# Kernel optimization log

Measured on AMD Instinct MI355X. Metric: run time of the kernel, lower is better.

Reference implementation:

```python
"""Hybrid decoder layer: parallel Griffin-style gated merge of two causal token mixers.

x (BATCH, SEQ, D_MODEL) -> pre-RMSNorm -> ONE combined input projection whose columns
are partitioned into [q | k | v | attn SiLU gate | ssm input u | ssm SiLU gate z |
merge-gate logits (2 x D_MODEL)].
  Branch A: sliding-window (128) grouped-query attention, NoPE, per-head QK RMSNorm,
            learned per-head attention sinks, banded 128-blocks; output * SiLU(gate).
  Branch B: S5-style diagonal complex SSM (groups of 16 channels sharing one 64-dim
            complex diagonal state, ZOH, per-group step), associative scan over positions,
            y = Re(C s) + D u, then GELU + GLU; output * SiLU(z).
Each branch is projected to D_MODEL, merged with per-channel sigmoid gates computed
from the normalised input, then one output projection and the residual add.
Output: (BATCH, SEQ, D_MODEL).
"""
import math
import jax, jax.numpy as jnp
from jax import lax
import numpy as np

D_MODEL = 2048
BATCH = 2
SEQ = 4096
DEPTH = 1

HEAD_DIM = 64
N_Q_HEADS = D_MODEL // 128
N_KV_HEADS = 4
Q_PER_KV = N_Q_HEADS // N_KV_HEADS
ATTN_W = N_Q_HEADS * HEAD_DIM
KV_W = N_KV_HEADS * HEAD_DIM
WINDOW = 128
BLOCK = 128
SSM_W = D_MODEL // 2
GROUP = 16
N_GROUPS = SSM_W // GROUP
STATE = 64
IN_SIZES = (ATTN_W, KV_W, KV_W, ATTN_W, SSM_W, SSM_W, D_MODEL, D_MODEL)
IN_W = sum(IN_SIZES)
NORM_EPS = 1e-6


def rms_norm(x, w):
    xf = x.astype(jnp.float32)
    y = xf * lax.rsqrt(jnp.mean(xf * xf, axis=-1, keepdims=True) + NORM_EPS)
    return (y * w.astype(jnp.float32)).astype(x.dtype)


def sliding_window_attention(q, k, v, sinks):
    b, l = q.shape[0], q.shape[1]
    nb = l // BLOCK
    qb = q.reshape(b, nb, BLOCK, N_KV_HEADS, Q_PER_KV, HEAD_DIM)
    kb = k.reshape(b, nb, BLOCK, N_KV_HEADS, HEAD_DIM)
    vb = v.reshape(b, nb, BLOCK, N_KV_HEADS, HEAD_DIM)
    k_prev = jnp.concatenate([jnp.zeros_like(kb[:, :1]), kb[:, :-1]], axis=1)
    v_prev = jnp.concatenate([jnp.zeros_like(vb[:, :1]), vb[:, :-1]], axis=1)
    kk = jnp.concatenate([k_prev, kb], axis=2)
    vv = jnp.concatenate([v_prev, vb], axis=2)
    scale = 1.0 / math.sqrt(HEAD_DIM)
    scores = jnp.einsum('bnqgrd,bnsgd->bngrqs', qb, kk).astype(jnp.float32) * scale
    q_loc = jnp.arange(BLOCK)[:, None] + BLOCK
    k_loc = jnp.arange(2 * BLOCK)[None, :]
    diff = q_loc - k_loc
    k_abs = (jnp.arange(nb)[:, None, None] - 1) * BLOCK + k_loc[None]
    valid = (diff >= 0)[None] & (diff < WINDOW)[None] & (k_abs >= 0)
    scores = jnp.where(valid[None, :, None, None], scores, -1e30)
    sink = jnp.broadcast_to(
        sinks.astype(jnp.float32).reshape(1, 1, N_KV_HEADS, Q_PER_KV, 1, 1),
        scores.shape[:-1] + (1,))
    probs = jax.nn.softmax(jnp.concatenate([scores, sink], axis=-1), axis=-1)[..., :-1]
    out = jnp.einsum('bngrqs,bnsgd->bnqgrd', probs.astype(v.dtype), vv)
    return out.reshape(b, l, ATTN_W)


def s5_ssm(u, A_re, A_im, log_dt, B_re, B_im, C_re, C_im, D_skip):
    dt = jnp.exp(log_dt)[:, None]
    mag = jnp.exp(dt * A_re)
    ab_re = mag * jnp.cos(dt * A_im)
    ab_im = mag * jnp.sin(dt * A_im)
    num_re = ab_re - 1.0
    num_im = ab_im
    den = A_re * A_re + A_im * A_im
    cf_re = (num_re * A_re + num_im * A_im) / den
    cf_im = (num_im * A_re - num_re * A_im) / den
    bu_re = jnp.einsum('blgh,gph->blgp', u, B_re)
    bu_im = jnp.einsum('blgh,gph->blgp', u, B_im)
    b_re = cf_re * bu_re - cf_im * bu_im
    b_im = cf_re * bu_im + cf_im * bu_re
    a_re = jnp.broadcast_to(ab_re, b_re.shape)
    a_im = jnp.broadcast_to(ab_im, b_im.shape)

    def combine(e1, e2):
        a1r, a1i, b1r, b1i = e1
        a2r, a2i, b2r, b2i = e2
        return (a2r * a1r - a2i * a1i,
                a2r * a1i + a2i * a1r,
                a2r * b1r - a2i * b1i + b2r,
                a2r * b1i + a2i * b1r + b2i)

    _, _, s_re, s_im = lax.associative_scan(combine, (a_re, a_im, b_re, b_im), axis=1)
    y = (jnp.einsum('blgp,ghp->blgh', s_re, C_re)
         - jnp.einsum('blgp,ghp->blgh', s_im, C_im)
         + D_skip * u)
    return y


def setup_inputs(seed: int = 0) -> dict:
    key = jax.random.key(seed)
    ks = jax.random.split(key, 20)
    f32 = jnp.float32
    n = jnp.arange(STATE, dtype=f32)
    x = jax.random.normal(ks[0], (BATCH, SEQ, D_MODEL), f32)
    norm_w = 1.0 + 0.02 * jax.random.normal(ks[1], (D_MODEL,), f32)
    w_in = jax.random.normal(ks[2], (D_MODEL, IN_W), f32) * D_MODEL ** -0.5
    q_norm_w = 1.0 + 0.02 * jax.random.normal(ks[3], (HEAD_DIM,), f32)
    k_norm_w = 1.0 + 0.02 * jax.random.normal(ks[4], (HEAD_DIM,), f32)
    sinks = jax.random.normal(ks[5], (N_Q_HEADS,), f32)
    w_attn_proj = jax.random.normal(ks[6], (ATTN_W, D_MODEL), f32) * ATTN_W ** -0.5
    A_re = -0.5 + 0.01 * jax.random.normal(ks[7], (N_GROUPS, STATE), f32)
    A_im = math.pi * n[None, :] + 0.01 * jax.random.normal(ks[8], (N_GROUPS, STATE), f32)
    log_dt = jax.random.uniform(ks[9], (N_GROUPS,), f32, math.log(1e-3), math.log(1e-1))
    b_scale = (2.0 * GROUP) ** -0.5
    B_re = jax.random.normal(ks[10], (N_GROUPS, STATE, GROUP), f32) * b_scale
    B_im = jax.random.normal(ks[11], (N_GROUPS, STATE, GROUP), f32) * b_scale
    c_scale = (2.0 * STATE) ** -0.5
    C_re = jax.random.normal(ks[12], (N_GROUPS, GROUP, STATE), f32) * c_scale
    C_im = jax.random.normal(ks[13], (N_GROUPS, GROUP, STATE), f32) * c_scale
    D_skip = jax.random.normal(ks[14], (N_GROUPS, GROUP), f32)
    w_glu = jax.random.normal(ks[15], (SSM_W, 2 * SSM_W), f32) * SSM_W ** -0.5
    b_glu = 0.01 * jax.random.normal(ks[16], (2 * SSM_W,), f32)
    w_ssm_proj = jax.random.normal(ks[17], (SSM_W, D_MODEL), f32) * SSM_W ** -0.5
    w_out = jax.random.normal(ks[18], (D_MODEL, D_MODEL), f32) * D_MODEL ** -0.5
    return {"x": x, "norm_w": norm_w, "w_in": w_in, "q_norm_w": q_norm_w,
            "k_norm_w": k_norm_w, "sinks": sinks, "w_attn_proj": w_attn_proj,
            "A_re": A_re, "A_im": A_im, "log_dt": log_dt, "B_re": B_re, "B_im": B_im,
            "C_re": C_re, "C_im": C_im, "D_skip": D_skip, "w_glu": w_glu,
            "b_glu": b_glu, "w_ssm_proj": w_ssm_proj, "w_out": w_out}


def reference(x, norm_w, w_in, q_norm_w, k_norm_w, sinks, w_attn_proj, A_re, A_im,
              log_dt, B_re, B_im, C_re, C_im, D_skip, w_glu, b_glu, w_ssm_proj, w_out):
    b, l, _ = x.shape
    split_pts = list(np.cumsum(IN_SIZES)[:-1])
    f32 = jnp.float32
    for _layer in range(DEPTH):
        h = rms_norm(x, norm_w)
        proj = h @ w_in
        q, k, v, a_gate, u, z, g_a, g_s = jnp.split(proj, split_pts, axis=-1)
        q = rms_norm(q.reshape(b, l, N_Q_HEADS, HEAD_DIM), q_norm_w)
        k = rms_norm(k.reshape(b, l, N_KV_HEADS, HEAD_DIM), k_norm_w)
        v = v.reshape(b, l, N_KV_HEADS, HEAD_DIM)
        attn = sliding_window_attention(q, k, v, sinks)
        y_a = (attn * jax.nn.silu(a_gate)) @ w_attn_proj
        u_g = u.reshape(b, l, N_GROUPS, GROUP).astype(f32)
        y_ssm = s5_ssm(u_g, A_re.astype(f32), A_im.astype(f32), log_dt.astype(f32),
                       B_re.astype(f32), B_im.astype(f32), C_re.astype(f32),
                       C_im.astype(f32), D_skip.astype(f32))
        y_ssm = jax.nn.gelu(y_ssm.reshape(b, l, SSM_W)).astype(x.dtype)
        glu_a, glu_b = jnp.split(y_ssm @ w_glu + b_glu, 2, axis=-1)
        y_s = (glu_a * jax.nn.sigmoid(glu_b) * jax.nn.silu(z)) @ w_ssm_proj
        merged = jax.nn.sigmoid(g_a) * y_a + jax.nn.sigmoid(g_s) * y_s
        x = x + merged @ w_out
    return x
```

## Files before the change

### kernel.hip

```cpp
#include <hip/hip_runtime.h>
#include <hip/hip_cooperative_groups.h>
#include <cstdio>
#include <cstdint>
namespace cg = cooperative_groups;
namespace pg8 {
#define PG8_LAS __attribute__((address_space(3)))
typedef unsigned short bf16_t;
typedef short bf16x8 __attribute__((ext_vector_type(8)));
typedef float f32x4 __attribute__((ext_vector_type(4)));
typedef unsigned u32x4 __attribute__((ext_vector_type(4)));
constexpr int BM = 256, BK = 64, HALF = 128, HTB = HALF * BK * 2  , STAGE_BYTES = 8 * HTB, NXCD = 8, WGM = 8;

__host__ __device__ __forceinline__ int lds_byte(int r, int c) { const int st = (r >> 4) * 2 + (c >> 5), rr = r & 15, cc = c & 31, ob = rr * 64 + cc * 2; return st * 1024 + (ob ^ (((ob >> 9) & 1) << 5)); }
__host__ __device__ __forceinline__ void stage_rc(int b, int& R, int& C) { const int st = b / 1024, sb = b % 1024, swz = sb ^ (((sb >> 9) & 1) << 5); R = (st >> 1) * 16 + swz / 64; C = (st & 1) * 32 + (swz % 64) / 2; }
__host__ __device__ __forceinline__ int perm32(int rho) { const int n = rho >> 4, i = rho & 15; return 8 * (i >> 2) + 4 * n + (i & 3); }

struct Unit { int pm, pn; };
struct Gemm { const bf16_t* A; const bf16_t* Bt; int M, N, K; };

struct StaticOrder {
    int nM, nN, nwg, G, c;
    __host__ __device__ void init(int M, int N, int G_, int c_) { nM = M / BM; nN = N / BM; nwg = nM * nN; G = G_; c = c_; }
    __host__ __device__ bool next(int i, Unit& u) const {
        const long L = (long)i * G + c; if (L >= nwg) return false;
// ... 159 lines not shown
struct EpiProj {
    static constexpr bool PERM = true, AFTER_DRAIN = false;
    bf16_t* O;
    __device__ __forceinline__ void operator()(const f32x4 (&acc)[2][2][4][2], const Unit& u, int wr, int wc, int fr, int fq) const {
        const int pn = u.pn;
        const int act = (pn >= 18) ? 2 : (((pn >= 6 && pn < 10) || (pn >= 14 && pn < 18)) ? 1 : 0);
        const int row0 = u.pm * BM + wr * 64 + fr, col0 = pn * BM + wc * 32 + 8 * fq;
#pragma unroll
        for (int ai = 0; ai < 2; ++ai)
#pragma unroll
            for (int m = 0; m < 4; ++m) { bf16_t* rowp = O + (size_t)(row0 + ai * HALF + m * 16) * INW + col0;
#pragma unroll
                for (int bj = 0; bj < 2; ++bj) { f32x4 v0 = acc[ai][bj][m][0], v1 = acc[ai][bj][m][1];
                    if (act == 1) {
#pragma unroll
                        for (int i = 0; i < 4; ++i) { v0[i] = fsilu(v0[i]); v1[i] = fsilu(v1[i]); } }
                    else if (act == 2) {
#pragma unroll
                        for (int i = 0; i < 4; ++i) { v0[i] = fsigmoid(v0[i]); v1[i] = fsigmoid(v1[i]); } }
                    u32x4 w; w.x = cvt_pk_bf16(v0[0], v0[1]); w.y = cvt_pk_bf16(v0[2], v0[3]); w.z = cvt_pk_bf16(v1[0], v1[1]); w.w = cvt_pk_bf16(v1[2], v1[3]);
                    *(u32x4*)(rowp + bj * HALF) = w; } }
    }
};
struct EpiYa {
    static constexpr bool PERM = true, AFTER_DRAIN = false;
    const bf16_t* P; bf16_t* Mg;
    __device__ __forceinline__ void operator()(const f32x4 (&acc)[2][2][4][2], const Unit& u, int wr, int wc, int fr, int fq) const {
        const int row0 = u.pm * BM + wr * 64 + fr, col0 = u.pn * BM + wc * 32 + 8 * fq;
#pragma unroll
        for (int ai = 0; ai < 2; ++ai)
#pragma unroll
            for (int m = 0; m < 4; ++m) { const size_t r = (size_t)(row0 + ai * HALF + m * 16);
#pragma unroll
                for (int bj = 0; bj < 2; ++bj) { const f32x4 v0 = acc[ai][bj][m][0], v1 = acc[ai][bj][m][1];
                    const u32x4 g = *(const u32x4*)(P + r * INW + C_GA + col0 + bj * HALF);
                    u32x4 w; w.x = cvt_pk_bf16(v0[0] * bflo(g.x), v0[1] * bfhi(g.x)); w.y = cvt_pk_bf16(v0[2] * bflo(g.y), v0[3] * bfhi(g.y));
                    w.z = cvt_pk_bf16(v1[0] * bflo(g.z), v1[1] * bfhi(g.z)); w.w = cvt_pk_bf16(v1[2] * bflo(g.w), v1[3] * bfhi(g.w));
                    *(u32x4*)(Mg + r * DM + col0 + bj * HALF) = w; } }
    }
};
struct EpiGlu {
    static constexpr bool PERM = true, AFTER_DRAIN = false;
    const bf16_t* P; bf16_t* T; const float* bias;
    __device__ __forceinline__ void operator()(const f32x4 (&acc)[2][2][4][2], const Unit& u, int wr, int wc, int fr, int fq) const {
        const int row0 = u.pm * BM + wr * 64 + fr, col0 = u.pn * HALF + wc * 32 + 8 * fq;
        const f32x4 ba0 = *(const f32x4*)(bias + col0), ba1 = *(const f32x4*)(bias + col0 + 4);
        const f32x4 bb0 = *(const f32x4*)(bias + 1024 + col0), bb1 = *(const f32x4*)(bias + 1024 + col0 + 4);
#pragma unroll
        for (int ai = 0; ai < 2; ++ai)
#pragma unroll
            for (int m = 0; m < 4; ++m) { const size_t r = (size_t)(row0 + ai * HALF + m * 16);
                const f32x4 a0 = acc[ai][0][m][0] + ba0, a1 = acc[ai][0][m][1] + ba1, b0 = acc[ai][1][m][0] + bb0, b1 = acc[ai][1][m][1] + bb1;
                const u32x4 z = *(const u32x4*)(P + r * INW + C_Z + col0);
                u32x4 w;
                w.x = cvt_pk_bf16(a0[0] * fsigmoid(b0[0]) * bflo(z.x), a0[1] * fsigmoid(b0[1]) * bfhi(z.x));
                w.y = cvt_pk_bf16(a0[2] * fsigmoid(b0[2]) * bflo(z.y), a0[3] * fsigmoid(b0[3]) * bfhi(z.y));
                w.z = cvt_pk_bf16(a1[0] * fsigmoid(b1[0]) * bflo(z.z), a1[1] * fsigmoid(b1[1]) * bfhi(z.z));
                w.w = cvt_pk_bf16(a1[2] * fsigmoid(b1[2]) * bflo(z.w), a1[3] * fsigmoid(b1[3]) * bfhi(z.w));
                *(u32x4*)(T + r * 1024 + col0) = w; }
    }
};
struct EpiYs {
    static constexpr bool PERM = true, AFTER_DRAIN = false;
    const bf16_t* P; bf16_t* Mg;
    __device__ __forceinline__ void operator()(const f32x4 (&acc)[2][2][4][2], const Unit& u, int wr, int wc, int fr, int fq) const {
        const int row0 = u.pm * BM + wr * 64 + fr, col0 = u.pn * BM + wc * 32 + 8 * fq;
#pragma unroll
        for (int ai = 0; ai < 2; ++ai)
#pragma unroll
            for (int m = 0; m < 4; ++m) { const size_t r = (size_t)(row0 + ai * HALF + m * 16);
#pragma unroll
                for (int bj = 0; bj < 2; ++bj) { const f32x4 v0 = acc[ai][bj][m][0], v1 = acc[ai][bj][m][1];
                    const u32x4 g = *(const u32x4*)(P + r * INW + C_GS + col0 + bj * HALF);
                    const u32x4 p = *(const u32x4*)(Mg + r * DM + col0 + bj * HALF);
                    u32x4 w; w.x = cvt_pk_bf16(bflo(p.x) + v0[0] * bflo(g.x), bfhi(p.x) + v0[1] * bfhi(g.x)); w.y = cvt_pk_bf16(bflo(p.y) + v0[2] * bflo(g.y), bfhi(p.y) + v0[3] * bfhi(g.y));
                    w.z = cvt_pk_bf16(bflo(p.z) + v1[0] * bflo(g.z), bfhi(p.z) + v1[1] * bfhi(g.z)); w.w = cvt_pk_bf16(bflo(p.w) + v1[2] * bflo(g.w), bfhi(p.w) + v1[3] * bfhi(g.w));
                    *(u32x4*)(Mg + r * DM + col0 + bj * HALF) = w; } }
    }
};
struct EpiOut {
    static constexpr bool PERM = true, AFTER_DRAIN = false;
    const float* X; float* O;
    __device__ __forceinline__ void operator()(const f32x4 (&acc)[2][2][4][2], const Unit& u, int wr, int wc, int fr, int fq) const {
        const int row0 = u.pm * BM + wr * 64 + fr, col0 = u.pn * BM + wc * 32 + 8 * fq;
#pragma unroll
        for (int ai = 0; ai < 2; ++ai)
#pragma unroll
            for (int m = 0; m < 4; ++m) { const size_t off = (size_t)(row0 + ai * HALF + m * 16) * DM + col0;
#pragma unroll
                for (int bj = 0; bj < 2; ++bj) {
                    const f32x4 x0 = *(const f32x4*)(X + off + bj * HALF), x1 = *(const f32x4*)(X + off + bj * HALF + 4);
                    *(f32x4*)(O + off + bj * HALF) = x0 + acc[ai][bj][m][0]; *(f32x4*)(O + off + bj * HALF + 4) = x1 + acc[ai][bj][m][1]; } }
    }
};
}

__device__ __forceinline__ float wave_sum(float v) {
#pragma unroll
    for (int o = 1; o < 64; o <<= 1) v += __shfl_xor(v, o);
    return v;
}
__device__ __forceinline__ void p0_transpose_item(const float* W, int K, int N, bf16_t* WT, bool glu, LAS float* scr, int item, int lane) {
    const int nblk = N / 32, kb = item / nblk, nb = item % nblk, k0 = 64 * kb, n0 = 32 * nb;
#pragma unroll 8
    for (int i = 0; i < 32; ++i) { const int kk = 2 * i + (lane >> 5); scr[kk * 33 + (lane & 31)] = W[(size_t)(k0 + kk) * N + n0 + (lane & 31)]; }
    asm volatile("s_waitcnt lgkmcnt(0)" ::: "memory");
    int d0 = n0;
    if (glu) d0 = (n0 < 1024) ? (256 * (n0 >> 7) + (n0 & 127)) : (256 * ((n0 - 1024) >> 7) + 128 + (n0 & 127));
    const int c = lane & 7;
#pragma unroll
    for (int j = 0; j < 4; ++j) { const int n = (lane >> 3) + 8 * j; const LAS float* s = scr + (8 * c) * 33 + n;
        u32x4 o; o.x = pk2(s[0 * 33], s[1 * 33]); o.y = pk2(s[2 * 33], s[3 * 33]); o.z = pk2(s[4 * 33], s[5 * 33]); o.w = pk2(s[6 * 33], s[7 * 33]);
        *(u32x4*)(WT + (size_t)(d0 + n) * K + k0 + 8 * c) = o; }
    asm volatile("s_waitcnt lgkmcnt(0)" ::: "memory");
}

struct Args { const float* in[19]; float* out; unsigned char* ws; int ph_lo, ph_hi; };

__device__ __forceinline__ void p0_prologue(const Args& a, LAS unsigned char* lds, int wave, int lane) {
    LAS float* scr = (LAS float*)(lds + wave * 16384);
    const int gw = blockIdx.x * 8 + wave, NGW = gridDim.x * 8;
    constexpr int I_IN = (DM / 64) * (INW / 32), I_A = (1024 / 64) * (2048 / 32), I_O = (2048 / 64) * (2048 / 32);
    constexpr int NITEMS = I_IN + 3 * I_A + I_O;
    unsigned char* ws = a.ws;
    for (int it = gw; it < NITEMS; it += NGW) {
        int r = it;
        if (r < I_IN) { p0_transpose_item(a.in[2], DM, INW, (bf16_t*)(ws + WS_WIN), false, scr, r, lane); continue; } r -= I_IN;
        if (r < I_A) { p0_transpose_item(a.in[6], 1024, 2048, (bf16_t*)(ws + WS_WATTN), false, scr, r, lane); continue; } r -= I_A;
        if (r < I_A) { p0_transpose_item(a.in[15], 1024, 2048, (bf16_t*)(ws + WS_WGLU), true, scr, r, lane); continue; } r -= I_A;
        if (r < I_A) { p0_transpose_item(a.in[17], 1024, 2048, (bf16_t*)(ws + WS_WSSM), false, scr, r, lane); continue; } r -= I_A;
        p0_transpose_item(a.in[18], 2048, 2048, (bf16_t*)(ws + WS_WOUT), false, scr, r, lane);
    }
    const float* x = a.in[0]; const float* nw = a.in[1]; bf16_t* H = (bf16_t*)(ws + WS_H);
    f32x4 wv[8];
#pragma unroll
    for (int j = 0; j < 8; ++j) wv[j] = *((const f32x4*)nw + lane + 64 * j);
    for (int m = gw; m < MTOK; m += NGW) {
        const f32x4* xr = (const f32x4*)(x + (size_t)m * DM) + lane;
        f32x4 v[8]; float s = 0.f;
#pragma unroll
        for (int j = 0; j < 8; ++j) { v[j] = xr[64 * j]; s += (v[j].x * v[j].x + v[j].y * v[j].y) + (v[j].z * v[j].z + v[j].w * v[j].w); }
        const float rstd = rsqrtf(wave_sum(s) * (1.f / DM) + 1e-6f);
        u32x2* o8 = (u32x2*)(H + (size_t)m * DM) + lane;
#pragma unroll
        for (int j = 0; j < 8; ++j) { u32x2 o; o.x = pk2(v[j].x * rstd * wv[j].x, v[j].y * rstd * wv[j].y); o.y = pk2(v[j].z * rstd * wv[j].z, v[j].w * rstd * wv[j].w); o8[64 * j] = o; }
    }
}

constexpr int KL_STRIDE = 144, VT_STRIDE = 528, KL_BYTES = 256 * KL_STRIDE;
__device__ __forceinline__ void attn_unit(LAS unsigned char* lds, const bf16_t* P, bf16_t* AttnG, const float* qw, const float* kw, const float* sinks, int b, int blk, int g, int tid) {
    const int lane = tid & 63, w = tid >> 6, fr = lane & 15, fq = lane >> 4;
    const long base = (long)b * SEQ + (long)blk * 128;
    LAS unsigned char* Kl = lds; LAS unsigned char* Vt = lds + KL_BYTES;
    {
        const int c = tid & 7;
        const f32x4 kw0 = *(const f32x4*)(kw + 8 * c), kw1 = *(const f32x4*)(kw + 8 * c + 4);
#pragma unroll
        for (int i = 0; i < 4; ++i) { const int key = (tid >> 3) + 64 * i; const long row = base - 128 + key;
            u32x4 raw = (u32x4){0u, 0u, 0u, 0u};
            if (blk > 0 || key >= 128) raw = *(const u32x4*)(P + (size_t)row * INW + C_K + g * 64 + 8 * c);
            float f[8] = {bflo(raw.x), bfhi(raw.x), bflo(raw.y), bfhi(raw.y), bflo(raw.z), bfhi(raw.z), bflo(raw.w), bfhi(raw.w)};
            float ss = 0.f;
#pragma unroll
            for (int e = 0; e < 8; ++e) ss += f[e] * f[e];
            ss += __shfl_xor(ss, 1); ss += __shfl_xor(ss, 2); ss += __shfl_xor(ss, 4);
            const float rstd = rsqrtf(ss * (1.f / 64.f) + 1e-6f);
            u32x4 o; o.x = pk2(f[0] * rstd * kw0[0], f[1] * rstd * kw0[1]); o.y = pk2(f[2] * rstd * kw0[2], f[3] * rstd * kw0[3]);
            o.z = pk2(f[4] * rstd * kw1[0], f[5] * rstd * kw1[1]); o.w = pk2(f[6] * rstd * kw1[2], f[7] * rstd * kw1[3]);
            *(LAS u32x4*)(Kl + key * KL_STRIDE + c * 16) = o; }
    }
    {
#pragma unroll
        for (int i = 0; i < 4; ++i) { const int key = lane + 64 * i; const long row = base - 128 + key;
            u32x4 raw = (u32x4){0u, 0u, 0u, 0u};
            if (blk > 0 || key >= 128) raw = *(const u32x4*)(P + (size_t)row * INW + C_V + g * 64 + 8 * w);
            LAS unsigned short* vp = (LAS unsigned short*)(Vt + (8 * w) * VT_STRIDE + key * 2);
            vp[0 * (VT_STRIDE / 2)] = (unsigned short)(raw.x & 0xffffu); vp[1 * (VT_STRIDE / 2)] = (unsigned short)(raw.x >> 16);
            vp[2 * (VT_STRIDE / 2)] = (unsigned short)(raw.y & 0xffffu); vp[3 * (VT_STRIDE / 2)] = (unsigned short)(raw.y >> 16);
            vp[4 * (VT_STRIDE / 2)] = (unsigned short)(raw.z & 0xffffu); vp[5 * (VT_STRIDE / 2)] = (unsigned short)(raw.z >> 16);
            vp[6 * (VT_STRIDE / 2)] = (unsigned short)(raw.w & 0xffffu); vp[7 * (VT_STRIDE / 2)] = (unsigned short)(raw.w >> 16); }
    }
    __syncthreads();
    const long tok = base + 16 * w + fr;
    const f32x4 qwa0 = *(const f32x4*)(qw + 8 * fq), qwa1 = *(const f32x4*)(qw + 8 * fq + 4), qwb0 = *(const f32x4*)(qw + 32 + 8 * fq), qwb1 = *(const f32x4*)(qw + 32 + 8 * fq + 4);
#pragma unroll 1
    for (int r = 0; r < 4; ++r) {
        const int h = 4 * g + r;
        const u32x4 r0 = *(const u32x4*)(P + (size_t)tok * INW + C_Q + h * 64 + 8 * fq), r1 = *(const u32x4*)(P + (size_t)tok * INW + C_Q + h * 64 + 32 + 8 * fq);
        float q0[8] = {bflo(r0.x), bfhi(r0.x), bflo(r0.y), bfhi(r0.y), bflo(r0.z), bfhi(r0.z), bflo(r0.w), bfhi(r0.w)};
        float q1[8] = {bflo(r1.x), bfhi(r1.x), bflo(r1.y), bfhi(r1.y), bflo(r1.z), bfhi(r1.z), bflo(r1.w), bfhi(r1.w)};
        float ss = 0.f;
#pragma unroll
        for (int e = 0; e < 8; ++e) ss += q0[e] * q0[e] + q1[e] * q1[e];
        ss += __shfl_xor(ss, 16); ss += __shfl_xor(ss, 32);
        const float qs = rsqrtf(ss * (1.f / 64.f) + 1e-6f) * (0.125f * LOG2E);
        u32x4 qa, qb;
        qa.x = pk2(q0[0] * qs * qwa0[0], q0[1] * qs * qwa0[1]); qa.y = pk2(q0[2] * qs * qwa0[2], q0[3] * qs * qwa0[3]); qa.z = pk2(q0[4] * qs * qwa1[0], q0[5] * qs * qwa1[1]); qa.w = pk2(q0[6] * qs * qwa1[2], q0[7] * qs * qwa1[3]);
        qb.x = pk2(q1[0] * qs * qwb0[0], q1[1] * qs * qwb0[1]); qb.y = pk2(q1[2] * qs * qwb0[2], q1[3] * qs * qwb0[3]); qb.z = pk2(q1[4] * qs * qwb1[0], q1[5] * qs * qwb1[1]); qb.w = pk2(q1[6] * qs * qwb1[2], q1[7] * qs * qwb1[3]);
        const bf16x8 qf0 = __builtin_bit_cast(bf16x8, qa), qf1 = __builtin_bit_cast(bf16x8, qb);
        f32x4 s[9];
#pragma unroll
        for (int tt = 0; tt < 9; ++tt) { const LAS unsigned char* kp = Kl + (16 * (w + tt) + fr) * KL_STRIDE + 16 * fq;
            const bf16x8 a0 = *(const LAS bf16x8*)kp, a1 = *(const LAS bf16x8*)(kp + 64);
            f32x4 z = (f32x4){0.f, 0.f, 0.f, 0.f};
            z = __builtin_amdgcn_mfma_f32_16x16x32_bf16(a0, qf0, z, 0, 0, 0); s[tt] = __builtin_amdgcn_mfma_f32_16x16x32_bf16(a1, qf1, z, 0, 0, 0); }
        const float sink2 = sinks[h] * LOG2E; float mx = sink2;
#pragma unroll
        for (int tt = 0; tt < 9; ++tt)
#pragma unroll
            for (int j = 0; j < 4; ++j) { const int diff = 128 + fr - 16 * tt - 4 * fq - j; const bool ok = (diff >= 0) && (diff < 128) && (blk > 0 || (w + tt) >= 8);
                s[tt][j] = ok ? s[tt][j] : -INFINITY; mx = fmaxf(mx, s[tt][j]); }
        mx = fmaxf(mx, __shfl_xor(mx, 16)); mx = fmaxf(mx, __shfl_xor(mx, 32));
        float l = 0.f;
#pragma unroll
        for (int tt = 0; tt < 9; ++tt)
#pragma unroll
            for (int j = 0; j < 4; ++j) { s[tt][j] = __builtin_amdgcn_exp2f(s[tt][j] - mx); l += s[tt][j]; }
        l += __shfl_xor(l, 16); l += __shfl_xor(l, 32); l += __builtin_amdgcn_exp2f(sink2 - mx);
        const float inv = 1.f / l;
        f32x4 o[4];
#pragma unroll
        for (int dt = 0; dt < 4; ++dt) o[dt] = (f32x4){0.f, 0.f, 0.f, 0.f};
#pragma unroll
        for (int cc = 0; cc < 5; ++cc) { const int T1 = w + 2 * cc; const int T2c = (T1 + 1 > 15) ? 15 : (T1 + 1);
            u32x4 pw; pw.x = pk2(s[2 * cc][0], s[2 * cc][1]); pw.y = pk2(s[2 * cc][2], s[2 * cc][3]);
            if (cc < 4) { pw.z = pk2(s[2 * cc + 1 > 8 ? 8 : 2 * cc + 1][0], s[2 * cc + 1 > 8 ? 8 : 2 * cc + 1][1]); pw.w = pk2(s[2 * cc + 1 > 8 ? 8 : 2 * cc + 1][2], s[2 * cc + 1 > 8 ? 8 : 2 * cc + 1][3]); } else { pw.z = 0u; pw.w = 0u; }
            const bf16x8 pf = __builtin_bit_cast(bf16x8, pw);
#pragma unroll
            for (int dt = 0; dt < 4; ++dt) { const LAS unsigned char* vp = Vt + (16 * dt + fr) * VT_STRIDE;
                const u32x2 lo = *(const LAS u32x2*)(vp + (16 * T1 + 4 * fq) * 2), hi = *(const LAS u32x2*)(vp + (16 * T2c + 4 * fq) * 2);
                u32x4 av; av.x = lo.x; av.y = lo.y; av.z = hi.x; av.w = hi.y;
                o[dt] = __builtin_amdgcn_mfma_f32_16x16x32_bf16(__builtin_bit_cast(bf16x8, av), pf, o[dt], 0, 0, 0); } }
#pragma unroll
        for (int dt = 0; dt < 4; ++dt) { const int col = h * 64 + 16 * dt + 4 * fq;
            const u32x2 gt = *(const u32x2*)(P + (size_t)tok * INW + C_AG + col);
            u32x2 ov; ov.x = pk2(o[dt][0] * inv * bflo(gt.x), o[dt][1] * inv * bfhi(gt.x)); ov.y = pk2(o[dt][2] * inv * bflo(gt.y), o[dt][3] * inv * bfhi(gt.y));
            *(u32x2*)(AttnG + (size_t)tok * 1024 + col) = ov; }
    }
    __syncthreads();
}

constexpr int SW_RS = 132, SW_BYTES = 16 * SW_RS * 4;
__device__ __forceinline__ unsigned packhl(float v) { const unsigned h = f2bf(v); const float r = v - bf2f(h); return h | (f2bf(r) << 16); }
template <bool PASSB>
__device__ __forceinline__ void ssm_item(LAS unsigned char* wl, const Args& a, const bf16_t* P, float* E, bf16_t* Yg, int b, int g, int c, int lane) {
    const int fr = lane & 15, fq = lane >> 4;
    const float* A_re = a.in[7]; const float* A_im = a.in[8]; const float* log_dt = a.in[9]; const float* B_re = a.in[10]; const float* B_im = a.in[11];
    const float* C_re = a.in[12]; const float* C_im = a.in[13]; const float* D_skip = a.in[14];
    const float dt = expf(log_dt[g]);
    float abr, abi;
    { const float ar = A_re[g * 64 + lane], ai = A_im[g * 64 + lane]; const float mag = expf(dt * ar); float sn, cs; sincosf(dt * ai, &sn, &cs); abr = mag * cs; abi = mag * sn; }
    bf16x8 bq[8];
#pragma unroll
    for (int q4 = 0; q4 < 4; ++q4) { const int p = 16 * q4 + fr;
        const float ar = A_re[g * 64 + p], ai = A_im[g * 64 + p]; const float mag = expf(dt * ar); float sn, cs; sincosf(dt * ai, &sn, &cs);
        const float nr = mag * cs - 1.0f, ni = mag * sn, den = ar * ar + ai * ai; const float cfr = (nr * ar + ni * ai) / den, cfi = (ni * ar - nr * ai) / den;
        const float* br = B_re + ((size_t)(g * 64 + p)) * 16 + 8 * (fq & 1); const float* bi = B_im + ((size_t)(g * 64 + p)) * 16 + 8 * (fq & 1);
        const f32x4 br0 = *(const f32x4*)br, br1 = *(const f32x4*)(br + 4), bi0 = *(const f32x4*)bi, bi1 = *(const f32x4*)(bi + 4);
        float vre[8], vim[8];
#pragma unroll
        for (int i = 0; i < 4; ++i) { vre[i] = cfr * br0[i] - cfi * bi0[i]; vim[i] = cfr * bi0[i] + cfi * br0[i]; vre[4 + i] = cfr * br1[i] - cfi * bi1[i]; vim[4 + i] = cfr * bi1[i] + cfi * br1[i]; }
        if (fq >= 2) {
#pragma unroll
            for (int i = 0; i < 8; ++i) { vre[i] = vre[i] - bf2f(f2bf(vre[i])); vim[i] = vim[i] - bf2f(f2bf(vim[i])); } }
        u32x4 wr_, wi_; wr_.x = pk2(vre[0], vre[1]); wr_.y = pk2(vre[2], vre[3]); wr_.z = pk2(vre[4], vre[5]); wr_.w = pk2(vre[6], vre[7]);
        wi_.x = pk2(vim[0], vim[1]); wi_.y = pk2(vim[2], vim[3]); wi_.z = pk2(vim[4], vim[5]); wi_.w = pk2(vim[6], vim[7]);
        bq[q4] = __builtin_bit_cast(bf16x8, wr_); bq[4 + q4] = __builtin_bit_cast(bf16x8, wi_); }
    bf16x8 cch[4], ccl[4]; float dsk[4];
    if (PASSB) {
#pragma unroll
        for (int ks = 0; ks < 4; ++ks) { const float* cp = ((ks < 2) ? C_re : C_im) + ((size_t)(g * 16 + fr)) * 64 + 32 * (ks & 1) + 8 * fq; const float sg = (ks < 2) ? 1.f : -1.f;
            const f32x4 c0 = *(const f32x4*)cp * sg, c1 = *(const f32x4*)(cp + 4) * sg;
            float v[8] = {c0[0], c0[1], c0[2], c0[3], c1[0], c1[1], c1[2], c1[3]}; float lo[8];
#pragma unroll
            for (int i = 0; i < 8; ++i) lo[i] = v[i] - bf2f(f2bf(v[i]));
            u32x4 wh, wl_; wh.x = pk2(v[0], v[1]); wh.y = pk2(v[2], v[3]); wh.z = pk2(v[4], v[5]); wh.w = pk2(v[6], v[7]);
            wl_.x = pk2(lo[0], lo[1]); wl_.y = pk2(lo[2], lo[3]); wl_.z = pk2(lo[4], lo[5]); wl_.w = pk2(lo[6], lo[7]);
            cch[ks] = __builtin_bit_cast(bf16x8, wh); ccl[ks] = __builtin_bit_cast(bf16x8, wl_); }
#pragma unroll
        for (int j = 0; j < 4; ++j) dsk[j] = D_skip[g * 16 + 4 * fq + j];
    }
    const long tok0 = (long)b * SEQ + (long)c * 64;
    u32x4 uq[4];
#pragma unroll
    for (int st = 0; st < 4; ++st) uq[st] = *(const u32x4*)(P + (size_t)(tok0 + 16 * st + fr) * INW + C_U + 16 * g + 8 * (fq & 1));
    float sr = 0.f, si = 0.f;
    const float* Eb = E + ((size_t)(b * 64 + g) * 64) * 128;
    if (PASSB) {
        float pr = abr, pi = abi;
#pragma unroll
        for (int i = 0; i < 6; ++i) { const float nr = pr * pr - pi * pi, ni = 2.f * pr * pi; pr = nr; pi = ni; }
#pragma unroll 8
        for (int cp = 0; cp < c; ++cp) { const float er = Eb[(size_t)cp * 128 + lane], ei = Eb[(size_t)cp * 128 + 64 + lane];
            const float nr = fmaf(pr, sr, fmaf(-pi, si, er)), ni = fmaf(pr, si, fmaf(pi, sr, ei)); sr = nr; si = ni; }
    }
    LAS float* W = (LAS float*)wl; LAS unsigned* Wu = (LAS unsigned*)wl;
#pragma unroll 1
    for (int st = 0; st < 4; ++st) {
        const bf16x8 uf = __builtin_bit_cast(bf16x8, uq[st]);
#pragma unroll
        for (int nt = 0; nt < 8; ++nt) { f32x4 z = (f32x4){0.f, 0.f, 0.f, 0.f};
            z = __builtin_amdgcn_mfma_f32_16x16x32_bf16(uf, bq[nt], z, 0, 0, 0);
#pragma unroll
            for (int j = 0; j < 4; ++j) W[(4 * fq + j) * SW_RS + 16 * nt + fr] = z[j]; }
        asm volatile("s_waitcnt lgkmcnt(0)" ::: "memory");
#pragma unroll
        for (int t = 0; t < 16; ++t) { const float br = W[t * SW_RS + lane], bi = W[t * SW_RS + 64 + lane];
            const float nr = fmaf(abr, sr, fmaf(-abi, si, br)), ni = fmaf(abr, si, fmaf(abi, sr, bi)); sr = nr; si = ni;
            if (PASSB) { Wu[t * SW_RS + lane] = packhl(sr); Wu[t * SW_RS + 64 + lane] = packhl(si); } }
        if (PASSB) {
            asm volatile("s_waitcnt lgkmcnt(0)" ::: "memory");
            f32x4 y = (f32x4){0.f, 0.f, 0.f, 0.f};
#pragma unroll
            for (int ks = 0; ks < 4; ++ks) { const LAS u32x4* sp = (const LAS u32x4*)(Wu + fr * SW_RS + 32 * ks + 8 * fq); const u32x4 d0 = sp[0], d1 = sp[1];
                u32x4 ah, al;
                ah.x = (d0.x & 0xffffu) | (d0.y << 16); ah.y = (d0.z & 0xffffu) | (d0.w << 16); ah.z = (d1.x & 0xffffu) | (d1.y << 16); ah.w = (d1.z & 0xffffu) | (d1.w << 16);
                al.x = (d0.x >> 16) | (d0.y & 0xffff0000u); al.y = (d0.z >> 16) | (d0.w & 0xffff0000u); al.z = (d1.x >> 16) | (d1.y & 0xffff0000u); al.w = (d1.z >> 16) | (d1.w & 0xffff0000u);
                const bf16x8 fh = __builtin_bit_cast(bf16x8, ah), fl = __builtin_bit_cast(bf16x8, al);
                y = __builtin_amdgcn_mfma_f32_16x16x32_bf16(cch[ks], fh, y, 0, 0, 0);
                y = __builtin_amdgcn_mfma_f32_16x16x32_bf16(cch[ks], fl, y, 0, 0, 0);
                y = __builtin_amdgcn_mfma_f32_16x16x32_bf16(ccl[ks], fh, y, 0, 0, 0); }
            const size_t trow = (size_t)(tok0 + 16 * st + fr);
            const u32x2 uu = *(const u32x2*)(P + trow * INW + C_U + 16 * g + 4 * fq);
            const float y0 = fgelu_tanh(y[0] + dsk[0] * bflo(uu.x)), y1 = fgelu_tanh(y[1] + dsk[1] * bfhi(uu.x)), y2 = fgelu_tanh(y[2] + dsk[2] * bflo(uu.y)), y3 = fgelu_tanh(y[3] + dsk[3] * bfhi(uu.y));
            u32x2 ov; ov.x = pk2(y0, y1); ov.y = pk2(y2, y3);
            *(u32x2*)(Yg + trow * 1024 + 16 * g + 4 * fq) = ov;
            asm volatile("s_waitcnt lgkmcnt(0)" ::: "memory");
        }
    }
    if (!PASSB) { float* Eo = E + ((size_t)((b * 64 + g) * 64 + c)) * 128; Eo[lane] = sr; Eo[64 + lane] = si; }
}

#define XB_TMO      128
#define XB_XCNT(j)  (256  + 64 * (j))
#define XB_XSUB(j)  (1280 + 64 * (j))
#define XB_XGEN(j)  (2304 + 64 * (j))
#define XB_TOP      3328
#define XB_TOPGEN   3392
#define XCD_BAR_WORDS 3456
#define XB_SPIN_CAP (1u << 18)

__device__ __forceinline__ unsigned xb_ld(unsigned* p)              { return __hip_atomic_load(p, __ATOMIC_RELAXED, __HIP_MEMORY_SCOPE_AGENT); }
__device__ __forceinline__ unsigned xb_add(unsigned* p, unsigned v) { return __hip_atomic_fetch_add(p, v, __ATOMIC_RELAXED, __HIP_MEMORY_SCOPE_AGENT); }
__device__ __forceinline__ unsigned xb_xcc_id() { return (unsigned)__builtin_amdgcn_s_getreg((3 << 11) | 20) & 0xFu; }
#define XB_SPIN(cond, bar) do { unsigned _sp = 0; while (cond) { __builtin_amdgcn_s_sleep(1); \
    if ((++_sp & 255u) == 0u) { if (xb_ld(&(bar)[XB_TMO])) break; if (_sp > XB_SPIN_CAP) { atomicAdd(&(bar)[XB_TMO], 1u); break; } } } } while (0)

struct XcdBarrier {
    unsigned* bar; unsigned x;
    volatile LAS unsigned* st;
};

__device__ __forceinline__ XcdBarrier xcd_barrier_post(unsigned* bar, volatile LAS unsigned* st) {
    XcdBarrier b; b.bar = bar; b.x = xb_xcc_id(); b.st = st;
    if (threadIdx.x == 0) (void)xb_add(&bar[XB_XCNT(b.x)], 1u);
    return b;
}
__device__ __forceinline__ void xcd_barrier_complete(unsigned* bar, unsigned x, unsigned& nloc, unsigned& nx) {
    const unsigned G = gridDim.x * gridDim.y * gridDim.z;
    unsigned sum, cnt, mine, sp = 0u;
    for (;;) {
        sum = 0u; cnt = 0u; mine = 0u;
#pragma unroll
        for (unsigned j = 0; j < 16; ++j) { const unsigned c = xb_ld(&bar[XB_XCNT(j)]); sum += c; cnt += (c > 0u) ? 1u : 0u; mine = (j == x) ? c : mine; }
        if (sum == G) break;
        __builtin_amdgcn_s_sleep(1);
        if ((++sp & 255u) == 0u) { if (xb_ld(&bar[XB_TMO])) break; if (sp > XB_SPIN_CAP) { atomicAdd(&bar[XB_TMO], 1u); break; } }
    }
    nloc = mine > 0u ? mine : 1u; nx = cnt > 0u ? cnt : 1u;
}

__device__ __forceinline__ void xcd_barrier(const XcdBarrier& b) {
    asm volatile("s_waitcnt vmcnt(0)" ::: "memory");
    __syncthreads();
    if (threadIdx.x == 0) {
        unsigned* bar = b.bar;
        __builtin_amdgcn_s_waitcnt(0);
        unsigned nloc = b.st[0], nx = b.st[1];
        if (nloc == 0u) { xcd_barrier_complete(bar, b.x, nloc, nx); b.st[0] = nloc; b.st[1] = nx; }
        const unsigned old = xb_add(&bar[XB_XSUB(b.x)], 1u);
        const unsigned gen = old / nloc;
        if (old + 1u == (gen + 1u) * nloc) {
            __builtin_amdgcn_fence(__ATOMIC_RELEASE, "agent");
            asm volatile("s_waitcnt vmcnt(0)" ::: "memory");
            const unsigned og = xb_add(&bar[XB_TOP], 1u);
            const unsigned tg = og / nx;
            if (og + 1u == (tg + 1u) * nx) xb_add(&bar[XB_TOPGEN], 1u);
            else XB_SPIN(xb_ld(&bar[XB_TOPGEN]) == tg, bar);
            __builtin_amdgcn_fence(__ATOMIC_ACQUIRE, "agent");
            xb_add(&bar[XB_XGEN(b.x)], 1u);
            asm volatile("s_waitcnt vmcnt(0)" ::: "memory");
        } else {
            XB_SPIN(xb_ld(&bar[XB_XGEN(b.x)]) == gen, bar);
            __builtin_amdgcn_fence(__ATOMIC_ACQUIRE, "agent");
            asm volatile("s_waitcnt vmcnt(0)" ::: "memory");
        }
    }
    __syncthreads();
}

__global__ void __launch_bounds__(512, 2) fwd(Args a) {
    extern __shared__ __attribute__((aligned(16))) unsigned char lds_raw[];
    LAS unsigned char* lds = (LAS unsigned char*)lds_raw;
    cg::grid_group grid = cg::this_grid();
    const int tid = threadIdx.x, lane = tid & 63, wave = __builtin_amdgcn_readfirstlane(tid >> 6);
    const int G = gridDim.x, bx = blockIdx.x;
    unsigned char* ws = a.ws;
    bf16_t* WinT = (bf16_t*)(ws + WS_WIN); bf16_t* WattnT = (bf16_t*)(ws + WS_WATTN); bf16_t* WgluT = (bf16_t*)(ws + WS_WGLU); bf16_t* WssmT = (bf16_t*)(ws + WS_WSSM); bf16_t* WoutT = (bf16_t*)(ws + WS_WOUT);
    bf16_t* H = (bf16_t*)(ws + WS_H); bf16_t* AttnG = (bf16_t*)(ws + WS_ATTNG); bf16_t* Yg = (bf16_t*)(ws + WS_YG); bf16_t* P = (bf16_t*)(ws + WS_P); bf16_t* Mg = (bf16_t*)(ws + WS_MG);
    bf16_t* T = (bf16_t*)((unsigned char*)a.out + OUT_T); float* E = (float*)((unsigned char*)a.out + OUT_E);
    const int lo = a.ph_lo, hi = a.ph_hi;
#define IN(k) (lo <= (k) && (k) < hi)
    if (tid < 16) ((LAS unsigned*)(lds + LDS_CTL))[tid] = 0u;
    __syncthreads();
    XcdBarrier bar = xcd_barrier_post((unsigned*)(ws + WS_BAR), (volatile LAS unsigned*)(lds + LDS_CTL) + 8);
    if (hi == 99) grid.sync();
#define SEAM(k) do { if (IN(k) && IN((k) + 1)) xcd_barrier(bar); } while (0)

    if (IN(0)) { p0_prologue(a, lds, wave, lane); __syncthreads(); }
    SEAM(0);
    if (IN(1)) { pg8::Gemm g{H, WinT, MTOK, INW, DM}; pg8::StaticOrder S; S.init(MTOK, INW, G, bx); pg8::EpiProj Ep{P};
        pg8::gemm_phase<pg8::EpiProj, pg8::StaticOrder, true, true>(lds, g, S, Ep); }
    SEAM(1);
    if (IN(2)) {
        for (int u = bx; u < 256; u += G) { const int g = u & 3, blk = (u >> 2) & 31, b = u >> 7; attn_unit(lds, P, AttnG, a.in[3], a.in[4], a.in[5], b, blk, g, tid); }
        const int gw = bx * 8 + wave, NGW = G * 8;
        for (int it = gw; it < 8192; it += NGW) { const int c = it & 63, g = (it >> 6) & 63, b = it >> 12; ssm_item<false>(lds + wave * SW_BYTES, a, P, E, Yg, b, g, c, lane); }
        __syncthreads();
    }
    SEAM(2);
    if (IN(3)) {
        const int gw = bx * 8 + wave, NGW = G * 8;
        for (int it = gw; it < 8192; it += NGW) { const int c = it & 63, g = (it >> 6) & 63, b = it >> 12; ssm_item<true>(lds + wave * SW_BYTES, a, P, E, Yg, b, g, c, lane); }
        __syncthreads();
        pg8::Gemm g{AttnG, WattnT, MTOK, DM, 1024}; pg8::StaticOrder S; S.init(MTOK, DM, G, bx); pg8::EpiYa Ep{P, Mg};
        pg8::gemm_phase<pg8::EpiYa, pg8::StaticOrder, true, true>(lds, g, S, Ep);
    }
    SEAM(3);
    if (IN(4)) { pg8::Gemm g{Yg, WgluT, MTOK, DM, 1024}; pg8::StaticOrder S; S.init(MTOK, DM, G, bx); pg8::EpiGlu Ep{P, T, a.in[16]};
        pg8::gemm_phase<pg8::EpiGlu, pg8::StaticOrder, true, true>(lds, g, S, Ep); }
    SEAM(4);
    if (IN(5)) { pg8::Gemm g{T, WssmT, MTOK, DM, 1024}; pg8::StaticOrder S; S.init(MTOK, DM, G, bx); pg8::EpiYs Ep{P, Mg};
        pg8::gemm_phase<pg8::EpiYs, pg8::StaticOrder, true, true>(lds, g, S, Ep); }
    SEAM(5);
    if (IN(6)) { pg8::Gemm g{Mg, WoutT, MTOK, DM, DM}; pg8::StaticOrder S; S.init(MTOK, DM, G, bx); pg8::EpiOut Ep{a.in[0], a.out};
        pg8::gemm_phase<pg8::EpiOut, pg8::StaticOrder, true, true>(lds, g, S, Ep); }
#undef IN
#undef SEAM
}

extern "C" void kernel_launch(void* const* d_in, const int* in_sizes, int n_in, void* d_out, int out_size, void* d_ws, size_t ws_size, hipStream_t stream) {
    static int grid = 0;
    if (grid == 0) {
        if (n_in != 19 || out_size != MTOK * DM || ws_size < WS_END) { fprintf(stderr, "kernel_launch: unexpected shapes (n_in %d out %d ws %zu)\n", n_in, out_size, ws_size); grid = -1; return; }
        int dev = 0, cus = 0, per_cu = 0;
        (void)hipGetDevice(&dev); (void)hipDeviceGetAttribute(&cus, hipDeviceAttributeMultiprocessorCount, dev);
        (void)hipFuncSetAttribute((const void*)fwd, hipFuncAttributeMaxDynamicSharedMemorySize, LDS_BYTES);
        (void)hipOccupancyMaxActiveBlocksPerMultiprocessor(&per_cu, (const void*)fwd, 512, LDS_BYTES);
        if (per_cu < 1) per_cu = 1;
        grid = cus * per_cu;
        (void)hipGetLastError();
    }
    if (grid < 0) return;
    if (MK_N_LAUNCHES == 1) (void)hipMemsetAsync((unsigned char*)d_ws + WS_BAR, 0, WS_BAR_BYTES, stream);
    Args a{};
    for (int i = 0; i < 19; ++i) a.in[i] = (const float*)d_in[i];
    a.out = (float*)d_out; a.ws = (unsigned char*)d_ws;
#if MK_N_LAUNCHES == 1
    a.ph_lo = 0; a.ph_hi = 7;
    void* args[] = {&a};
    hipError_t e = hipLaunchCooperativeKernel((const void*)fwd, dim3(grid), dim3(512), args, LDS_BYTES, stream);
    if (e != hipSuccess) fprintf(stderr, "cooperative launch failed: %s (grid %d)\n", hipGetErrorString(e), grid);
#else
    for (int ph = 0; ph < 7; ++ph) { a.ph_lo = ph; a.ph_hi = ph + 1; hipLaunchKernelGGL(fwd, dim3(grid), dim3(512), LDS_BYTES, stream, a); }
#endif
}
```

Baseline: 669.0 us.

## Enlarge SSM chunks, swap MFMA operand layout, and prefetch attention Q/gate loads

The SSM scan chunk grows from 64 to 256 tokens, giving 16 chunks per group instead of 64. This cuts the number of items and shrinks the serial cross-chunk carry loop in pass B, but each item now runs a longer serial scan. The SSM MFMA operands are swapped so the B-projection results are written to LDS as f32x4 and read back as interleaved re/im pairs, and the hi/lo C-projection operands load directly as bf16x8. U loads are software-prefetched one step ahead. In attention, all Q and gate loads for the four heads are issued before the K/V staging and the head loop is unrolled, which hides global latency at the cost of extra registers.

```diff
diff --git a/kernel.hip b/kernel.hip
--- a/kernel.hip
+++ b/kernel.hip
@@ -335,6 +335,13 @@
     const int lane = tid & 63, w = tid >> 6, fr = lane & 15, fq = lane >> 4;
     const long base = (long)b * SEQ + (long)blk * 128;
     LAS unsigned char* Kl = lds; LAS unsigned char* Vt = lds + KL_BYTES;
+    const long tok = base + 16 * w + fr;
+    u32x4 qraw[4][2]; u32x2 graw[4][4];
+#pragma unroll
+    for (int r = 0; r < 4; ++r) { const int h = 4 * g + r;
+        qraw[r][0] = *(const u32x4*)(P + (size_t)tok * INW + C_Q + h * 64 + 8 * fq); qraw[r][1] = *(const u32x4*)(P + (size_t)tok * INW + C_Q + h * 64 + 32 + 8 * fq);
+#pragma unroll
+        for (int dt = 0; dt < 4; ++dt) graw[r][dt] = *(const u32x2*)(P + (size_t)tok * INW + C_AG + h * 64 + 16 * dt + 4 * fq); }
     {
         const int c = tid & 7;
         const f32x4 kw0 = *(const f32x4*)(kw + 8 * c), kw1 = *(const f32x4*)(kw + 8 * c + 4);
@@ -364,12 +371,11 @@
             vp[6 * (VT_STRIDE / 2)] = (unsigned short)(raw.w & 0xffffu); vp[7 * (VT_STRIDE / 2)] = (unsigned short)(raw.w >> 16); }
     }
     __syncthreads();
-    const long tok = base + 16 * w + fr;
     const f32x4 qwa0 = *(const f32x4*)(qw + 8 * fq), qwa1 = *(const f32x4*)(qw + 8 * fq + 4), qwb0 = *(const f32x4*)(qw + 32 + 8 * fq), qwb1 = *(const f32x4*)(qw + 32 + 8 * fq + 4);
-#pragma unroll 1
+#pragma unroll
     for (int r = 0; r < 4; ++r) {
         const int h = 4 * g + r;
-        const u32x4 r0 = *(const u32x4*)(P + (size_t)tok * INW + C_Q + h * 64 + 8 * fq), r1 = *(const u32x4*)(P + (size_t)tok * INW + C_Q + h * 64 + 32 + 8 * fq);
+        const u32x4 r0 = qraw[r][0], r1 = qraw[r][1];
         float q0[8] = {bflo(r0.x), bfhi(r0.x), bflo(r0.y), bfhi(r0.y), bflo(r0.z), bfhi(r0.z), bflo(r0.w), bfhi(r0.w)};
         float q1[8] = {bflo(r1.x), bfhi(r1.x), bflo(r1.y), bfhi(r1.y), bflo(r1.z), bfhi(r1.z), bflo(r1.w), bfhi(r1.w)};
         float ss = 0.f;
@@ -416,7 +422,7 @@
                 o[dt] = __builtin_amdgcn_mfma_f32_16x16x32_bf16(__builtin_bit_cast(bf16x8, av), pf, o[dt], 0, 0, 0); } }
 #pragma unroll
         for (int dt = 0; dt < 4; ++dt) { const int col = h * 64 + 16 * dt + 4 * fq;
-            const u32x2 gt = *(const u32x2*)(P + (size_t)tok * INW + C_AG + col);
+            const u32x2 gt = graw[r][dt];
             u32x2 ov; ov.x = pk2(o[dt][0] * inv * bflo(gt.x), o[dt][1] * inv * bfhi(gt.x)); ov.y = pk2(o[dt][2] * inv * bflo(gt.y), o[dt][3] * inv * bfhi(gt.y));
             *(u32x2*)(AttnG + (size_t)tok * 1024 + col) = ov; }
     }
@@ -424,7 +430,8 @@
 }
 
 constexpr int SW_RS = 132, SW_BYTES = 16 * SW_RS * 4;
-__device__ __forceinline__ unsigned packhl(float v) { const unsigned h = f2bf(v); const float r = v - bf2f(h); return h | (f2bf(r) << 16); }
+constexpr int SSM_CH = 256, SSM_NCH = SEQ / SSM_CH, SSM_NST = SSM_CH / 16, SSM_ITEMS = 2 * 64 * SSM_NCH;
+typedef float f32x2 __attribute__((ext_vector_type(2)));
 template <bool PASSB>
 __device__ __forceinline__ void ssm_item(LAS unsigned char* wl, const Args& a, const bf16_t* P, float* E, bf16_t* Yg, int b, int g, int c, int lane) {
     const int fr = lane & 15, fq = lane >> 4;
@@ -435,26 +442,26 @@
     { const float ar = A_re[g * 64 + lane], ai = A_im[g * 64 + lane]; const float mag = expf(dt * ar); float sn, cs; sincosf(dt * ai, &sn, &cs); abr = mag * cs; abi = mag * sn; }
     bf16x8 bq[8];
 #pragma unroll
-    for (int q4 = 0; q4 < 4; ++q4) { const int p = 16 * q4 + fr;
+    for (int nt = 0; nt < 8; ++nt) { const int p = 8 * nt + (fr >> 1);
         const float ar = A_re[g * 64 + p], ai = A_im[g * 64 + p]; const float mag = expf(dt * ar); float sn, cs; sincosf(dt * ai, &sn, &cs);
         const float nr = mag * cs - 1.0f, ni = mag * sn, den = ar * ar + ai * ai; const float cfr = (nr * ar + ni * ai) / den, cfi = (ni * ar - nr * ai) / den;
         const float* br = B_re + ((size_t)(g * 64 + p)) * 16 + 8 * (fq & 1); const float* bi = B_im + ((size_t)(g * 64 + p)) * 16 + 8 * (fq & 1);
         const f32x4 br0 = *(const f32x4*)br, br1 = *(const f32x4*)(br + 4), bi0 = *(const f32x4*)bi, bi1 = *(const f32x4*)(bi + 4);
-        float vre[8], vim[8];
-#pragma unroll
-        for (int i = 0; i < 4; ++i) { vre[i] = cfr * br0[i] - cfi * bi0[i]; vim[i] = cfr * bi0[i] + cfi * br0[i]; vre[4 + i] = cfr * br1[i] - cfi * bi1[i]; vim[4 + i] = cfr * bi1[i] + cfi * br1[i]; }
+        const float m0 = (fr & 1) ? cfi : cfr, m1 = (fr & 1) ? cfr : -cfi;
+        float v[8];
+#pragma unroll
+        for (int i = 0; i < 4; ++i) { v[i] = m0 * br0[i] + m1 * bi0[i]; v[4 + i] = m0 * br1[i] + m1 * bi1[i]; }
         if (fq >= 2) {
 #pragma unroll
-            for (int i = 0; i < 8; ++i) { vre[i] = vre[i] - bf2f(f2bf(vre[i])); vim[i] = vim[i] - bf2f(f2bf(vim[i])); } }
-        u32x4 wr_, wi_; wr_.x = pk2(vre[0], vre[1]); wr_.y = pk2(vre[2], vre[3]); wr_.z = pk2(vre[4], vre[5]); wr_.w = pk2(vre[6], vre[7]);
-        wi_.x = pk2(vim[0], vim[1]); wi_.y = pk2(vim[2], vim[3]); wi_.z = pk2(vim[4], vim[5]); wi_.w = pk2(vim[6], vim[7]);
-        bq[q4] = __builtin_bit_cast(bf16x8, wr_); bq[4 + q4] = __builtin_bit_cast(bf16x8, wi_); }
+            for (int i = 0; i < 8; ++i) v[i] = v[i] - bf2f(f2bf(v[i])); }
+        u32x4 w_; w_.x = pk2(v[0], v[1]); w_.y = pk2(v[2], v[3]); w_.z = pk2(v[4], v[5]); w_.w = pk2(v[6], v[7]);
+        bq[nt] = __builtin_bit_cast(bf16x8, w_); }
     bf16x8 cch[4], ccl[4]; float dsk[4];
     if (PASSB) {
 #pragma unroll
-        for (int ks = 0; ks < 4; ++ks) { const float* cp = ((ks < 2) ? C_re : C_im) + ((size_t)(g * 16 + fr)) * 64 + 32 * (ks & 1) + 8 * fq; const float sg = (ks < 2) ? 1.f : -1.f;
-            const f32x4 c0 = *(const f32x4*)cp * sg, c1 = *(const f32x4*)(cp + 4) * sg;
-            float v[8] = {c0[0], c0[1], c0[2], c0[3], c1[0], c1[1], c1[2], c1[3]}; float lo[8];
+        for (int ks = 0; ks < 4; ++ks) { const size_t co = ((size_t)(g * 16 + fr)) * 64 + 16 * ks + 4 * fq;
+            const f32x4 cr = *(const f32x4*)(C_re + co), ci = *(const f32x4*)(C_im + co);
+            float v[8] = {cr[0], -ci[0], cr[1], -ci[1], cr[2], -ci[2], cr[3], -ci[3]}; float lo[8];
 #pragma unroll
             for (int i = 0; i < 8; ++i) lo[i] = v[i] - bf2f(f2bf(v[i]));
             u32x4 wh, wl_; wh.x = pk2(v[0], v[1]); wh.y = pk2(v[2], v[3]); wh.z = pk2(v[4], v[5]); wh.w = pk2(v[6], v[7]);
@@ -463,55 +470,57 @@
 #pragma unroll
         for (int j = 0; j < 4; ++j) dsk[j] = D_skip[g * 16 + 4 * fq + j];
     }
-    const long tok0 = (long)b * SEQ + (long)c * 64;
-    u32x4 uq[4];
-#pragma unroll
-    for (int st = 0; st < 4; ++st) uq[st] = *(const u32x4*)(P + (size_t)(tok0 + 16 * st + fr) * INW + C_U + 16 * g + 8 * (fq & 1));
+    const long tok0 = (long)b * SEQ + (long)c * SSM_CH;
+    const bf16_t* up = P + (size_t)(tok0 + fr) * INW + C_U + 16 * g;
     float sr = 0.f, si = 0.f;
-    const float* Eb = E + ((size_t)(b * 64 + g) * 64) * 128;
     if (PASSB) {
+        const float* Eb = E + ((size_t)(b * 64 + g) * SSM_NCH) * 128;
         float pr = abr, pi = abi;
 #pragma unroll
-        for (int i = 0; i < 6; ++i) { const float nr = pr * pr - pi * pi, ni = 2.f * pr * pi; pr = nr; pi = ni; }
-#pragma unroll 8
+        for (int i = 0; i < 8; ++i) { const float nr = pr * pr - pi * pi, ni = 2.f * pr * pi; pr = nr; pi = ni; }
         for (int cp = 0; cp < c; ++cp) { const float er = Eb[(size_t)cp * 128 + lane], ei = Eb[(size_t)cp * 128 + 64 + lane];
             const float nr = fmaf(pr, sr, fmaf(-pi, si, er)), ni = fmaf(pr, si, fmaf(pi, sr, ei)); sr = nr; si = ni; }
     }
     LAS float* W = (LAS float*)wl; LAS unsigned* Wu = (LAS unsigned*)wl;
+    u32x4 ucur = *(const u32x4*)(up + 8 * (fq & 1));
+    u32x2 uucur = (u32x2){0u, 0u};
+    if (PASSB) uucur = *(const u32x2*)(up + 4 * fq);
 #pragma unroll 1
-    for (int st = 0; st < 4; ++st) {
-        const bf16x8 uf = __builtin_bit_cast(bf16x8, uq[st]);
+    for (int st = 0; st < SSM_NST; ++st) {
+        const int stn = (st + 1 < SSM_NST) ? st + 1 : st;
+        const u32x4 unext = *(const u32x4*)(up + (size_t)stn * 16 * INW + 8 * (fq & 1));
+        u32x2 uunext = (u32x2){0u, 0u};
+        if (PASSB) uunext = *(const u32x2*)(up + (size_t)stn * 16 * INW + 4 * fq);
+        const bf16x8 uf = __builtin_bit_cast(bf16x8, ucur);
 #pragma unroll
         for (int nt = 0; nt < 8; ++nt) { f32x4 z = (f32x4){0.f, 0.f, 0.f, 0.f};
-            z = __builtin_amdgcn_mfma_f32_16x16x32_bf16(uf, bq[nt], z, 0, 0, 0);
-#pragma unroll
-            for (int j = 0; j < 4; ++j) W[(4 * fq + j) * SW_RS + 16 * nt + fr] = z[j]; }
+            z = __builtin_amdgcn_mfma_f32_16x16x32_bf16(bq[nt], uf, z, 0, 0, 0);
+            *(LAS f32x4*)(W + fr * SW_RS + 16 * nt + 4 * fq) = z; }
         asm volatile("s_waitcnt lgkmcnt(0)" ::: "memory");
-#pragma unroll
-        for (int t = 0; t < 16; ++t) { const float br = W[t * SW_RS + lane], bi = W[t * SW_RS + 64 + lane];
-            const float nr = fmaf(abr, sr, fmaf(-abi, si, br)), ni = fmaf(abr, si, fmaf(abi, sr, bi)); sr = nr; si = ni;
-            if (PASSB) { Wu[t * SW_RS + lane] = packhl(sr); Wu[t * SW_RS + 64 + lane] = packhl(si); } }
+        f32x2 bb[16];
+#pragma unroll
+        for (int t = 0; t < 16; ++t) bb[t] = *(const LAS f32x2*)(W + t * SW_RS + 2 * lane);
+        asm volatile("s_waitcnt lgkmcnt(0)" ::: "memory");
+#pragma unroll
+        for (int t = 0; t < 16; ++t) {
+            const float nr = fmaf(abr, sr, fmaf(-abi, si, bb[t].x)), ni = fmaf(abr, si, fmaf(abi, sr, bb[t].y)); sr = nr; si = ni;
+            if (PASSB) { const unsigned hh = pk2(sr, si); const unsigned ll = pk2(sr - bflo(hh), si - bfhi(hh)); Wu[t * SW_RS + lane] = hh; Wu[t * SW_RS + 64 + lane] = ll; } }
         if (PASSB) {
             asm volatile("s_waitcnt lgkmcnt(0)" ::: "memory");
             f32x4 y = (f32x4){0.f, 0.f, 0.f, 0.f};
 #pragma unroll
-            for (int ks = 0; ks < 4; ++ks) { const LAS u32x4* sp = (const LAS u32x4*)(Wu + fr * SW_RS + 32 * ks + 8 * fq); const u32x4 d0 = sp[0], d1 = sp[1];
-                u32x4 ah, al;
-                ah.x = (d0.x & 0xffffu) | (d0.y << 16); ah.y = (d0.z & 0xffffu) | (d0.w << 16); ah.z = (d1.x & 0xffffu) | (d1.y << 16); ah.w = (d1.z & 0xffffu) | (d1.w << 16);
-                al.x = (d0.x >> 16) | (d0.y & 0xffff0000u); al.y = (d0.z >> 16) | (d0.w & 0xffff0000u); al.z = (d1.x >> 16) | (d1.y & 0xffff0000u); al.w = (d1.z >> 16) | (d1.w & 0xffff0000u);
-                const bf16x8 fh = __builtin_bit_cast(bf16x8, ah), fl = __builtin_bit_cast(bf16x8, al);
+            for (int ks = 0; ks < 4; ++ks) { const bf16x8 fh = *(const LAS bf16x8*)(Wu + fr * SW_RS + 16 * ks + 4 * fq), fl = *(const LAS bf16x8*)(Wu + fr * SW_RS + 64 + 16 * ks + 4 * fq);
                 y = __builtin_amdgcn_mfma_f32_16x16x32_bf16(cch[ks], fh, y, 0, 0, 0);
                 y = __builtin_amdgcn_mfma_f32_16x16x32_bf16(cch[ks], fl, y, 0, 0, 0);
                 y = __builtin_amdgcn_mfma_f32_16x16x32_bf16(ccl[ks], fh, y, 0, 0, 0); }
-            const size_t trow = (size_t)(tok0 + 16 * st + fr);
-            const u32x2 uu = *(const u32x2*)(P + trow * INW + C_U + 16 * g + 4 * fq);
-            const float y0 = fgelu_tanh(y[0] + dsk[0] * bflo(uu.x)), y1 = fgelu_tanh(y[1] + dsk[1] * bfhi(uu.x)), y2 = fgelu_tanh(y[2] + dsk[2] * bflo(uu.y)), y3 = fgelu_tanh(y[3] + dsk[3] * bfhi(uu.y));
+            const float y0 = fgelu_tanh(y[0] + dsk[0] * bflo(uucur.x)), y1 = fgelu_tanh(y[1] + dsk[1] * bfhi(uucur.x)), y2 = fgelu_tanh(y[2] + dsk[2] * bflo(uucur.y)), y3 = fgelu_tanh(y[3] + dsk[3] * bfhi(uucur.y));
             u32x2 ov; ov.x = pk2(y0, y1); ov.y = pk2(y2, y3);
-            *(u32x2*)(Yg + trow * 1024 + 16 * g + 4 * fq) = ov;
+            *(u32x2*)(Yg + (size_t)(tok0 + 16 * st + fr) * 1024 + 16 * g + 4 * fq) = ov;
             asm volatile("s_waitcnt lgkmcnt(0)" ::: "memory");
         }
-    }
-    if (!PASSB) { float* Eo = E + ((size_t)((b * 64 + g) * 64 + c)) * 128; Eo[lane] = sr; Eo[64 + lane] = si; }
+        ucur = unext; uucur = uunext;
+    }
+    if (!PASSB) { float* Eo = E + ((size_t)((b * 64 + g) * SSM_NCH + c)) * 128; Eo[lane] = sr; Eo[64 + lane] = si; }
 }
 
 #define XB_TMO      128
@@ -608,13 +617,13 @@
     if (IN(2)) {
         for (int u = bx; u < 256; u += G) { const int g = u & 3, blk = (u >> 2) & 31, b = u >> 7; attn_unit(lds, P, AttnG, a.in[3], a.in[4], a.in[5], b, blk, g, tid); }
         const int gw = bx * 8 + wave, NGW = G * 8;
-        for (int it = gw; it < 8192; it += NGW) { const int c = it & 63, g = (it >> 6) & 63, b = it >> 12; ssm_item<false>(lds + wave * SW_BYTES, a, P, E, Yg, b, g, c, lane); }
+        for (int it = gw; it < SSM_ITEMS; it += NGW) { const int c = it & (SSM_NCH - 1), g = (it / SSM_NCH) & 63, b = it / (SSM_NCH * 64); ssm_item<false>(lds + wave * SW_BYTES, a, P, E, Yg, b, g, c, lane); }
         __syncthreads();
     }
     SEAM(2);
     if (IN(3)) {
         const int gw = bx * 8 + wave, NGW = G * 8;
-        for (int it = gw; it < 8192; it += NGW) { const int c = it & 63, g = (it >> 6) & 63, b = it >> 12; ssm_item<true>(lds + wave * SW_BYTES, a, P, E, Yg, b, g, c, lane); }
+        for (int it = gw; it < SSM_ITEMS; it += NGW) { const int c = it & (SSM_NCH - 1), g = (it / SSM_NCH) & 63, b = it / (SSM_NCH * 64); ssm_item<true>(lds + wave * SW_BYTES, a, P, E, Yg, b, g, c, lane); }
         __syncthreads();
         pg8::Gemm g{AttnG, WattnT, MTOK, DM, 1024}; pg8::StaticOrder S; S.init(MTOK, DM, G, bx); pg8::EpiYa Ep{P, Mg};
         pg8::gemm_phase<pg8::EpiYa, pg8::StaticOrder, true, true>(lds, g, S, Ep);
```

Result: faster. 626.6 us (-6.3%).
